# Kernel optimization log

Hardware: AMD Instinct MI355X
Metric: run time of the kernel (lower is better)

The kernel has to match this reference:

```python
import math
import functools
import jax
import jax.numpy as jnp
from jax import lax

D_MODEL = 1024
BATCH = 16
SEQ = 2048
DEPTH = 2

GRID_W = 64
CTX_LEN = 256
CHUNK = 64
EPS = 1e-6
N_MOD = 6

HY_WIDTH = D_MODEL // 4
HY_ORDER = 2
HY_SHORT = 3
HY_EMB = 33
HY_HIDDEN = 64
HY_FAST_DECAY = 0.3
HY_SLOW_DECAY = 1.5
HY_TARGET = 1e-2
GDN_HEADS = D_MODEL // 256
GDN_DK = 128
GDN_DV = 128
GDN_SHORT = 3
RET_HEADS = D_MODEL // 256
RET_DK = 64
RET_DV = 64
ROPE_BASE = 10000.0

MIX_WIDTH = HY_WIDTH + GDN_HEADS * GDN_DV + RET_HEADS * RET_DV
FFN_HIDDEN = ((8 * D_MODEL + 3 * 256 - 1) // (3 * 256)) * 256
IN_SIZES = (
    3 * HY_WIDTH,
    2 * GDN_HEADS * GDN_DK + GDN_HEADS * GDN_DV,
    GDN_HEADS * GDN_DV,
    2 * GDN_HEADS,
    2 * GDN_HEADS,
    RET_HEADS * RET_DK,
    RET_HEADS * RET_DK,
    RET_HEADS * RET_DV,
    RET_HEADS * RET_DV,
)
IN_WIDTH = sum(IN_SIZES)


def rmsnorm(x, g):
    xf = x.astype(jnp.float32)
    y = xf * lax.rsqrt(jnp.mean(xf * xf, axis=-1, keepdims=True) + EPS)
    return (y * g.astype(jnp.float32)).astype(x.dtype)


def modulate(h, shift, scale):
    return h * (1 + scale) + shift


def split_cols(p, sizes):
    parts, start = [], 0
    for s in sizes:
        parts.append(p[..., start:start + s])
        start += s
    return parts


def short_conv(x, w):
    k_w = w.shape[0]
    pad = k_w // 2
    L = x.shape[1]
    xp = jnp.pad(x, ((0, 0), (pad, pad), (0, 0)))
    return sum(xp[:, j:j + L] * w[j] for j in range(k_w))


def to_heads(t, n_heads, d_head):
    b, l, _ = t.shape
    return t.reshape(b, l, n_heads, d_head).transpose(0, 2, 1, 3).astype(jnp.float32)


def l2norm(x):
    return x * lax.rsqrt(jnp.sum(x * x, axis=-1, keepdims=True) + EPS)


def hyena_filters(L, lp):
    pos = jnp.arange(L, dtype=jnp.float32)
    t = jnp.linspace(0.0, 1.0, L, dtype=jnp.float32)
    bands = (HY_EMB - 1) // 2
    f = jnp.linspace(1e-4, bands - 1, bands, dtype=jnp.float32)
    ang = (2.0 * math.pi / L) * pos[:, None] * f[None, :]
    z = jnp.concatenate([t[:, None], jnp.cos(ang), -jnp.sin(ang)], axis=-1)
    h = jnp.sin(lp['hy_f_freq1'] * (z @ lp['hy_f_w1'] + lp['hy_f_b1']))
    h = jnp.sin(lp['hy_f_freq2'] * (h @ lp['hy_f_w2'] + lp['hy_f_b2']))
    h = (h @ lp['hy_f_w3']).astype(jnp.float32).reshape(L, HY_ORDER, 2, HY_WIDTH)
    max_decay = math.log(HY_TARGET) / HY_FAST_DECAY
    min_decay = math.log(HY_TARGET) / HY_SLOW_DECAY
    deltas = jnp.abs(jnp.linspace(min_decay, max_decay, HY_WIDTH, dtype=jnp.float32))
    window = jnp.exp(-t[:, None] * deltas[None, :])
    return h * window[:, None, None, :]


def two_sided_kernel(h_pos, h_neg):
    return jnp.concatenate([h_pos, jnp.zeros_like(h_pos[:1]), h_neg[:0:-1]], axis=0)


def long_conv(u, kern):
    L = u.shape[1]
    uf = jnp.fft.rfft(u, n=2 * L, axis=1)
    kf = jnp.fft.rfft(kern, axis=0)
    return jnp.fft.irfft(uf * kf[None], n=2 * L, axis=1)[:, :L]


def hyena_mixer(p, lp):
    L = p.shape[1]
    p = (short_conv(p, lp['hy_conv_w']) + lp['hy_conv_b']).astype(jnp.float32)
    v, x1, x2 = jnp.split(p, 3, axis=-1)
    h = hyena_filters(L, lp)
    bias_d = lp['hy_bias'].astype(jnp.float32)
    z = v
    for n, gate in enumerate((x1, x2)):
        kern = two_sided_kernel(h[:, n, 0], h[:, n, 1])
        z = gate * (long_conv(z, kern) + z * bias_d[n])
    return z


def gdn_prepare(qkv, a, b, lp):
    qkv = jax.nn.silu(short_conv(qkv, lp['gdn_conv_w']))
    q, k, v = split_cols(qkv, (GDN_HEADS * GDN_DK, GDN_HEADS * GDN_DK, GDN_HEADS * GDN_DV))
    q = l2norm(to_heads(q, GDN_HEADS, GDN_DK)) * (GDN_DK ** -0.5)
    k = l2norm(to_heads(k, GDN_HEADS, GDN_DK))
    v = to_heads(v, GDN_HEADS, GDN_DV)
    bsz, L, _ = a.shape
    a = a.astype(jnp.float32).reshape(bsz, L, 2, GDN_HEADS)
    b = b.astype(jnp.float32).reshape(bsz, L, 2, GDN_HEADS)
    a_log = lp['gdn_a_log'].astype(jnp.float32)
    dt_bias = lp['gdn_dt_bias'].astype(jnp.float32)
    g = -jnp.exp(a_log) * jax.nn.softplus(a + dt_bias)
    beta = jax.nn.sigmoid(b)
    return q, k, v, g.transpose(2, 0, 3, 1), beta.transpose(2, 0, 3, 1)


def gated_delta_chunk(q, k, v, g, beta, s0):
    bsz, nh, L, dk = q.shape
    dv = v.shape[-1]
    n = L // CHUNK
    if s0 is None:
        s0 = jnp.zeros((bsz, nh, dk, dv), jnp.float32)
    q, k, v = (t.reshape(bsz, nh, n, CHUNK, t.shape[-1]) for t in (q, k, v))
    g, beta = (t.reshape(bsz, nh, n, CHUNK) for t in (g, beta))
    gc = jnp.cumsum(g, axis=-1)
    idx = jnp.arange(CHUNK)
    incl = idx[:, None] >= idx[None, :]
    strict = idx[:, None] > idx[None, :]
    decay = jnp.exp(jnp.where(incl, gc[..., :, None] - gc[..., None, :], -jnp.inf))
    kb = k * beta[..., None]
    lmat = jnp.where(strict, jnp.einsum('bhncd,bhnsd->bhncs', kb, k) * decay, 0.0)
    eye = jnp.eye(CHUNK, dtype=jnp.float32)
    t_inv = lax.linalg.triangular_solve(eye + lmat, jnp.broadcast_to(eye, lmat.shape),
                                        left_side=True, lower=True, unit_diagonal=True)
    u = jnp.einsum('bhncs,bhnsv->bhncv', t_inv, v * beta[..., None])
    w = jnp.einsum('bhncs,bhnsd->bhncd', t_inv, kb * jnp.exp(gc)[..., None])
    attn = jnp.einsum('bhncd,bhnsd->bhncs', q, k) * decay
    qg = q * jnp.exp(gc)[..., None]
    kg = k * jnp.exp(gc[..., -1:] - gc)[..., None]
    glast = jnp.exp(gc[..., -1])

    def step(s, xs):
        u_n, w_n, attn_n, qg_n, kg_n, gl_n = xs
        v_new = u_n - jnp.einsum('bhck,bhkv->bhcv', w_n, s)
        o = jnp.einsum('bhck,bhkv->bhcv', qg_n, s) + jnp.einsum('bhcs,bhsv->bhcv', attn_n, v_new)
        s = s * gl_n[..., None, None] + jnp.einsum('bhck,bhcv->bhkv', kg_n, v_new)
        return s, o

    xs = tuple(jnp.moveaxis(t, 2, 0) for t in (u, w, attn, qg, kg, glast))
    s, o = lax.scan(step, s0, xs)
    return jnp.moveaxis(o, 0, 2).reshape(bsz, nh, L, dv), s


def axial_rope_angles(rows_n):
    row = jnp.repeat(jnp.arange(rows_n, dtype=jnp.float32), GRID_W)
    col = jnp.tile(jnp.arange(GRID_W, dtype=jnp.float32), rows_n)
    nf = RET_DK // 4
    inv = ROPE_BASE ** (-jnp.arange(nf, dtype=jnp.float32) / nf)
    ang = jnp.concatenate([row[:, None] * inv, col[:, None] * inv], axis=-1)
    return jnp.cos(ang), jnp.sin(ang)


def apply_rope(x, cos, sin):
    x1, x2 = jnp.split(x, 2, axis=-1)
    return jnp.concatenate([x1 * cos - x2 * sin, x1 * sin + x2 * cos], axis=-1)


def ret_prepare(q, k, v, rope):
    q = to_heads(q, RET_HEADS, RET_DK)
    k = to_heads(k, RET_HEADS, RET_DK) * (RET_DK ** -0.5)
    v = to_heads(v, RET_HEADS, RET_DV)
    if rope is not None:
        q, k = apply_rope(q, *rope), apply_rope(k, *rope)
    return q, k, v


def retention_chunk(q, k, v, s0, log_gamma):
    bsz, nh, L, dk = q.shape
    dv = v.shape[-1]
    n = L // CHUNK
    if s0 is None:
        s0 = jnp.zeros((bsz, nh, dk, dv), jnp.float32)
    q, k, v = (t.reshape(bsz, nh, n, CHUNK, t.shape[-1]) for t in (q, k, v))
    idx = jnp.arange(CHUNK, dtype=jnp.float32)
    rel = idx[:, None] - idx[None, :]
    dmat = jnp.exp(jnp.where(rel >= 0, rel * log_gamma[:, None, None], -jnp.inf))
    scores = jnp.einsum('bhncd,bhnsd->bhncs', q, k) * dmat[None, :, None]
    inner = jnp.einsum('bhncs,bhnsv->bhncv', scores, v)
    qd = q * jnp.exp((idx + 1.0)[None, :] * log_gamma[:, None])[None, :, None, :, None]
    kd = k * jnp.exp((CHUNK - 1.0 - idx)[None, :] * log_gamma[:, None])[None, :, None, :, None]
    g_chunk = jnp.exp(CHUNK * log_gamma)[None, :, None, None]

    def step(s, xs):
        qd_n, kd_n, v_n = xs
        o = jnp.einsum('bhck,bhkv->bhcv', qd_n, s)
        s = s * g_chunk + jnp.einsum('bhck,bhcv->bhkv', kd_n, v_n)
        return s, o

    xs = tuple(jnp.moveaxis(t, 2, 0) for t in (qd, kd, v))
    s, o_cross = lax.scan(step, s0, xs)
    o = inner + jnp.moveaxis(o_cross, 0, 2)
    return o.reshape(bsz, nh, L, dv), s


def prefix_scan(scan_fn, ctx_seq, lat_seq, reverse):
    if reverse:
        ctx_seq = tuple(jnp.flip(t, 2) for t in ctx_seq)
        lat_seq = tuple(jnp.flip(t, 2) for t in lat_seq)
    o_ctx, s_ctx = scan_fn(*ctx_seq, None)
    o_lat, _ = scan_fn(*lat_seq, s_ctx)
    if reverse:
        o_ctx, o_lat = jnp.flip(o_ctx, 2), jnp.flip(o_lat, 2)
    return o_ctx, o_lat


def gdn_output(o, z, norm_g):
    bsz, nh, L, dv = o.shape
    o = o.transpose(0, 2, 1, 3)
    z = z.astype(jnp.float32).reshape(bsz, L, nh, dv)
    y = o * lax.rsqrt(jnp.mean(o * o, axis=-1, keepdims=True) + EPS) * norm_g.astype(jnp.float32)
    return (y * jax.nn.silu(z)).reshape(bsz, L, nh * dv)


def ret_output(o, gate):
    bsz, nh, L, dv = o.shape
    o = o.transpose(0, 2, 1, 3)
    mu = jnp.mean(o, axis=-1, keepdims=True)
    var = jnp.mean(jnp.square(o - mu), axis=-1, keepdims=True)
    y = ((o - mu) * lax.rsqrt(var + EPS)).reshape(bsz, L, nh * dv)
    return y * jax.nn.silu(gate.astype(jnp.float32))


def token_mixers(h_lat, h_ctx, rope, lp, need_ctx):
    lat = split_cols(h_lat @ lp['w_in'], IN_SIZES)
    ctx = split_cols(h_ctx @ lp['w_in'], IN_SIZES)
# ... rest of the reference not shown
```

## Files before the change

### kernel.hip

```cpp
#include <hip/hip_runtime.h>
#include <hip/hip_cooperative_groups.h>
#include <cstdio>
#include <cstdint>
namespace cg = cooperative_groups;

#ifndef MK_MULTI
#define MK_MULTI 0
#endif

#ifndef PHM
#define PHM 0xFFFF
#endif
#ifndef DUP
#define DUP 0
#endif
#define LAS __attribute__((address_space(3)))
typedef unsigned short bf16_t;
typedef short bf16x8 __attribute__((ext_vector_type(8)));
typedef float f32x4 __attribute__((ext_vector_type(4)));
typedef unsigned u32x4 __attribute__((ext_vector_type(4)));
typedef unsigned u32x2 __attribute__((ext_vector_type(2)));

constexpr int DM = 1024, NB = 16, SEQ = 2048, CTXL = 256, NLAT = NB * SEQ, NCTX = NB * CTXL, NTOK = NLAT + NCTX;
constexpr int INW = 3856, FFH = 2816;
// ... 146 lines not shown
            PG8_STAGE(PG8_SB(1, 1), b3 + hstep, voffB);
            PG8_WAIT_V(6); PG8_BAR; PG8_MMA(1, 1, At, B1); PG8_BAR;
        }
        E(acc, cpm, cpn, csp, wr, wc, fr, fq);
        if (!has_next) break;
#pragma unroll
        for (int a = 0; a < 2; ++a)
#pragma unroll
            for (int b = 0; b < 2; ++b)
#pragma unroll
                for (int m = 0; m < 4; ++m)
#pragma unroll
                    for (int n = 0; n < 2; ++n) acc[a][b][m][n] = (f32x4){0.f, 0.f, 0.f, 0.f};
        cpm = npm; cpn = npn; ck0 = nk0; cnk = nnk; csp = nsp; cA = nA; cB = nB; ++ui;
    }
    PG8_WAIT_V(0);
    if (wr == 0) PG8_BAR;
    PG8_BAR;
}

struct EpiProj {
    static constexpr bool PERM = true;
    bf16_t* hyproj; bf16_t* proj; float* ab; bf16_t* halo;
    __device__ __forceinline__ void operator()(const f32x4 (&acc)[2][2][4][2], const int upm, const int upn, const int usplit, int wr, int wc, int fr, int fq) const {
        const int row0 = upm * BM + wr * 64 + fr;
#pragma unroll
        for (int ai = 0; ai < 2; ++ai)
#pragma unroll
            for (int m = 0; m < 4; ++m) {
                const size_t row = (size_t)(row0 + ai * HALF + m * 16);
#pragma unroll
                for (int bj = 0; bj < 2; ++bj) {
                    const f32x4 v0 = acc[ai][bj][m][0], v1 = acc[ai][bj][m][1];
                    const int col = upn * BM + bj * HALF + wc * 32 + 8 * fq;
                    if (upn == 15) {
                        if (bj == 0 && wc == 0 && fq < 2) { float* d = ab + row * 16 + 8 * fq; *(f32x4*)d = v0; *(f32x4*)(d + 4) = v1; }
                    } else {
                        u32x4 o; o.x = cvt_pk_bf16(v0[0], v0[1]); o.y = cvt_pk_bf16(v0[2], v0[3]); o.z = cvt_pk_bf16(v1[0], v1[1]); o.w = cvt_pk_bf16(v1[2], v1[3]);
                        bf16_t* d = (upn < 3) ? (hyproj + row * 768 + col) : (proj + row * 3072 + (col - 768));
                        *(u32x4*)d = o;
                        if (upn >= 3 && upn < 9) {
                            if (fr == 0 && m == 0) *(u32x4*)(halo + ((row >> 6) * 2) * 1536 + (col - 768)) = o;
                            if (fr == 15 && m == 3) *(u32x4*)(halo + ((row >> 6) * 2 + 1) * 1536 + (col - 768)) = o;
                        }
                    }
                }
            }
    }
};
struct EpiRes {
    static constexpr bool PERM = false;
    const float* src_lat; const float* src_ctx; float* dst_lat; float* dst_ctx; const float* gate;
    float* slab;
    __device__ __forceinline__ void operator()(const f32x4 (&acc)[2][2][4][2], const int upm, const int upn, const int usplit, int wr, int wc, int fr, int fq) const {
        const int row0 = upm * BM + wr * 64 + fr, col0 = upn * BM + wc * 32 + 4 * fq;
        if (usplit) {
            float* sl = slab + ((size_t)(usplit - 1) * NCTX + (row0 - NLAT)) * DM + col0;
#pragma unroll
            for (int ai = 0; ai < 2; ++ai)
#pragma unroll
                for (int m = 0; m < 4; ++m)
#pragma unroll
                    for (int bj = 0; bj < 2; ++bj)
#pragma unroll
                        for (int n = 0; n < 2; ++n) *(f32x4*)(sl + (size_t)(ai * HALF + m * 16) * DM + bj * HALF + n * 16) = acc[ai][bj][m][n];
            return;
        }
        const bool lat = upm * BM < NLAT; const int b = lat ? ((upm * BM) >> 11) : 16;
        const float* gp = gate + (size_t)b * 6144 + col0;
        f32x4 gv[2][2];
#pragma unroll
        for (int bj = 0; bj < 2; ++bj)
#pragma unroll
            for (int n = 0; n < 2; ++n) gv[bj][n] = *(const f32x4*)(gp + bj * HALF + n * 16);
        const float* sb = lat ? src_lat : src_ctx - (size_t)NLAT * DM; float* db = lat ? dst_lat : dst_ctx - (size_t)NLAT * DM;
#pragma unroll
        for (int ai = 0; ai < 2; ++ai)
#pragma unroll
            for (int mh = 0; mh < 2; ++mh) {
                f32x4 xv[2][2][2];
#pragma unroll
                for (int m = 0; m < 2; ++m)
#pragma unroll
                    for (int bj = 0; bj < 2; ++bj)
#pragma unroll
                        for (int n = 0; n < 2; ++n) xv[m][bj][n] = *(const f32x4*)(sb + (size_t)(row0 + ai * HALF + (mh * 2 + m) * 16) * DM + col0 + bj * HALF + n * 16);
                __builtin_amdgcn_sched_barrier(0);
#pragma unroll
                for (int m = 0; m < 2; ++m)
#pragma unroll
                    for (int bj = 0; bj < 2; ++bj)
#pragma unroll
                        for (int n = 0; n < 2; ++n) *(f32x4*)(db + (size_t)(row0 + ai * HALF + (mh * 2 + m) * 16) * DM + col0 + bj * HALF + n * 16) = xv[m][bj][n] + gv[bj][n] * acc[ai][bj][mh * 2 + m][n];
            }
    }
};
struct EpiSwiglu {
    static constexpr bool PERM = true;
    bf16_t* hid;
    __device__ __forceinline__ void operator()(const f32x4 (&acc)[2][2][4][2], const int upm, const int upn, const int usplit, int wr, int wc, int fr, int fq) const {
        const int row0 = upm * BM + wr * 64 + fr, col = upn * 128 + wc * 32 + 8 * fq;
#pragma unroll
        for (int ai = 0; ai < 2; ++ai)
#pragma unroll
            for (int m = 0; m < 4; ++m) {
                const size_t row = (size_t)(row0 + ai * HALF + m * 16);
                float r[8];
#pragma unroll
                for (int n = 0; n < 2; ++n)
#pragma unroll
                    for (int j = 0; j < 4; ++j) { const float gv = acc[ai][0][m][n][j], uv = acc[ai][1][m][n][j]; r[n * 4 + j] = gv * __builtin_amdgcn_rcpf(1.f + __expf(-gv)) * uv; }
                u32x4 o; o.x = cvt_pk_bf16(r[0], r[1]); o.y = cvt_pk_bf16(r[2], r[3]); o.z = cvt_pk_bf16(r[4], r[5]); o.w = cvt_pk_bf16(r[6], r[7]);
                *(u32x4*)(hid + row * FFH + col) = o;
            }
    }
};
}

__device__ __forceinline__ int wt_map(int mode, int n) {
    if (mode == 1) return n < 2816 ? n : (n < 2832 ? 3840 + (n - 2816) : n - 16);
    if (mode == 2) { const int j = n < FFH ? n : n - FFH; return (j >> 7) * 256 + (n < FFH ? 0 : 128) + (j & 127); }
    return n;
}
__device__ NOINL void prep_weights(const LAS Params* lp, int l, LAS unsigned char* lds, int first = 0) {
    Params p; LP(w_in); LP(w_out); LP(ffn_w_in); LP(ffn_w_out); LP(Wt_in); LP(Wt_out); LP(Wt_f1); LP(Wt_f2);
    const int tid = otid();
    const int I0 = 16 * 16, I1 = 16 * 4, I2 = 16 * 22, I3 = 44 * 4, NI = I0 + I1 + I2 + I3;
    const float* W; bf16_t* Wt; int K, N, mode, k0, n0;
    auto resolve = [&](int it) {
        int r = it;
        if (r < I0) { W = p.w_in + (size_t)l * DM * INW; K = DM; N = INW; Wt = p.Wt_in; mode = 1; }
        else if ((r -= I0) < I1) { W = p.w_out + (size_t)l * DM * DM; K = DM; N = DM; Wt = p.Wt_out; mode = 0; }
        else if ((r -= I1) < I2) { W = p.ffn_w_in + (size_t)l * DM * 2 * FFH; K = DM; N = 2 * FFH; Wt = p.Wt_f1; mode = 2; }
        else { r -= I2; W = p.ffn_w_out + (size_t)l * FFH * DM; K = FFH; N = DM; Wt = p.Wt_f2; mode = 0; }
        const int ntn = (N + 255) / 256; k0 = (r / ntn) * 64; n0 = (r % ntn) * 256;
    };
    f32x4 v[2][4];
    auto issue = [&]() {
#pragma unroll
        for (int pass = 0; pass < 2; ++pass)
#pragma unroll
            for (int q = 0; q < 4; ++q) {
                const int kk = pass * 32 + (tid >> 4), nn = q * 64 + (tid & 15) * 4;
                v[pass][q] = (n0 + nn < N) ? *(const f32x4*)(W + (size_t)(k0 + kk) * N + n0 + nn) : (f32x4){0.f, 0.f, 0.f, 0.f};
            }
    };
    int it = first + blockIdx.x, buf = 0;
    __syncthreads();
    if (it < NI) { resolve(it); issue(); }
    for (; it < NI; it += gridDim.x) {
        LAS bf16_t* ts = (LAS bf16_t*)(lds + buf * 36864);
#pragma unroll
        for (int pass = 0; pass < 2; ++pass)
#pragma unroll
            for (int q = 0; q < 4; ++q) {
                const int kk = pass * 32 + (tid >> 4), nn = q * 64 + (tid & 15) * 4;
                ts[(nn + 0) * 72 + kk] = f2bf(v[pass][q][0]); ts[(nn + 1) * 72 + kk] = f2bf(v[pass][q][1]); ts[(nn + 2) * 72 + kk] = f2bf(v[pass][q][2]); ts[(nn + 3) * 72 + kk] = f2bf(v[pass][q][3]);
            }
        const int nn = tid >> 1, k32 = (tid & 1) * 32;
        const bool ok = n0 + nn < N;
        bf16_t* d = Wt + (size_t)wt_map(mode, ok ? n0 + nn : 0) * K + k0 + k32;
        if (it + (int)gridDim.x < NI) { resolve(it + gridDim.x); issue(); }
        __syncthreads();
        if (ok) {
#pragma unroll
            for (int q = 0; q < 4; ++q) *(u32x4*)(d + q * 8) = *(const LAS u32x4*)(ts + nn * 72 + k32 + q * 8);
        }
        buf ^= 1;
    }
    u32x4 z = {0u, 0u, 0u, 0u};
    for (size_t i = (size_t)blockIdx.x * 512 + tid; i < (size_t)240 * DM / 8; i += (size_t)gridDim.x * 512) *(u32x4*)(p.Wt_in + (size_t)3856 * DM + i * 8) = z;
}
__device__ NOINL void prep_mod(const LAS Params* lp, LAS unsigned char* lds) {
    Params p; LP(c); LP(c_ctx); LP(mod_w); LP(mod_b); LP(modbuf);
    LAS float* sc = (LAS float*)lds;
    LAS float* red = (LAS float*)(lds + 17 * 1024 * 4);
    const int tid = otid(), w = tid >> 6, lane = tid & 63;
    bool have = false;
    for (int it = blockIdx.x; it < 2 * 96; it += gridDim.x) {
        const int l = it / 96, n0 = (it % 96) * 64;
        __syncthreads();
        if (!have) { for (int i = tid; i < 17 * 1024; i += 512) { const float v = i < 16 * 1024 ? p.c[i] : p.c_ctx[i - 16 * 1024]; sc[i] = siluf(v); } have = true; __syncthreads(); }
        float acc[17];
#pragma unroll
        for (int r = 0; r < 17; ++r) acc[r] = 0.f;
        const float* wp = p.mod_w + (size_t)l * DM * 6144 + n0 + lane;
#pragma unroll 4
        for (int k = w * 128; k < w * 128 + 128; k += 4) {
            const float w0 = wp[(size_t)k * 6144], w1 = wp[(size_t)(k + 1) * 6144], w2 = wp[(size_t)(k + 2) * 6144], w3 = wp[(size_t)(k + 3) * 6144];
#pragma unroll
            for (int r = 0; r < 17; ++r) { const f32x4 sv = *(const LAS f32x4*)(sc + r * 1024 + k); acc[r] += sv[0] * w0 + sv[1] * w1 + sv[2] * w2 + sv[3] * w3; }
        }
#pragma unroll
        for (int r = 0; r < 17; ++r) red[(w * 17 + r) * 64 + lane] = acc[r];
        __syncthreads();
        for (int i = tid; i < 17 * 64; i += 512) {
            const int r = i >> 6, nn = i & 63; float s = p.mod_b[l * 6144 + n0 + nn];
#pragma unroll
            for (int ww = 0; ww < 8; ++ww) s += red[(ww * 17 + r) * 64 + nn];
            p.modbuf[((size_t)l * 17 + r) * 6144 + n0 + nn] = s;
// ... 7 lines not shown
    LAS float* h2 = h1 + 8 * 64;
    const int tid = otid();
    const float* w1 = p.hy_f_w1 + l * 33 * 64; const float* b1 = p.hy_f_b1 + l * 64; const float* f1 = p.hy_f_freq1 + l * 64;
    const float* w2 = p.hy_f_w2 + l * 64 * 64; const float* b2 = p.hy_f_b2 + l * 64; const float* f2 = p.hy_f_freq2 + l * 64;
    const float* w3 = p.hy_f_w3 + (size_t)l * 64 * 1024;
    const int nit = with_ctx ? 288 : 256;
    for (int it = (blockIdx.x + 64) % gridDim.x; it < nit; it += gridDim.x) {
        const bool isc = it >= 256; const int L = isc ? CTXL : SEQ; const int p0 = (isc ? it - 256 : it) * 8;
        bf16_t* F = isc ? p.Fc : p.Fl;
        __syncthreads();
        if (tid < 264) {
            const int pp = tid / 33, e = tid % 33; const float pos = (float)(p0 + pp);
            float v;
            if (e == 0) v = pos / (float)(L - 1);
            else { const int k = (e - 1) & 15; const float fk = 1e-4f + (float)k * ((15.f - 1e-4f) / 15.f); const float ang = (6.283185307179586f / (float)L) * pos * fk; v = e <= 16 ? cosf(ang) : -sinf(ang); }
            zz[pp * 33 + e] = v;
        }
        __syncthreads();
        { const int pp = tid >> 6, j = tid & 63; float s = b1[j];
#pragma unroll 3
          for (int e = 0; e < 33; ++e) s += zz[pp * 33 + e] * w1[e * 64 + j];
          h1[pp * 64 + j] = sinf(f1[j] * s); }
        __syncthreads();
        { const int pp = tid >> 6, j = tid & 63; float s = b2[j];
#pragma unroll 4
          for (int e = 0; e < 64; ++e) s += h1[pp * 64 + e] * w2[e * 64 + j];
          h2[pp * 64 + j] = sinf(f2[j] * s); }
        __syncthreads();
#pragma unroll 1
        for (int cc = 0; cc < 2; ++cc) {
            const int col = tid + cc * 512;
            float acc[8];
#pragma unroll
            for (int pp = 0; pp < 8; ++pp) acc[pp] = 0.f;
#pragma unroll 4
            for (int j = 0; j < 64; ++j) { const float wv = w3[j * 1024 + col];
#pragma unroll
                for (int pp = 0; pp < 8; ++pp) acc[pp] += h2[pp * 64 + j] * wv; }
            const int order = col >> 9, side = (col >> 8) & 1, c = col & 255;
            const float delta = 3.0701134573253945f + (float)c * ((15.350567286626973f - 3.0701134573253945f) / 255.f);
            bf16_t* Fr = F + ((size_t)order * 256 + c) * (2 * L);
#pragma unroll
            for (int pp = 0; pp < 8; ++pp) {
                const int pos = p0 + pp; const float tpos = (float)pos / (float)(L - 1);
                const float v = acc[pp] * __expf(-tpos * delta);
                if (side == 0) Fr[L - pos] = f2bf(v);
                else if (pos > 0) Fr[L + pos] = f2bf(v);
                else Fr[0] = 0;
            }
        }
    }
}

__device__ NOINL void norm_mod_phase(const float* lat, const float* ctxp, int nrows, const float* g, const float* mod  , int si, bf16_t* hb,
                                     const float* slab = nullptr  , const float* sgate = nullptr  , float* wb = nullptr  ) {
    const int tid = otid(), w = tid >> 6, lane = tid & 63;
    const int stride = gridDim.x * 8;
    for (int row = blockIdx.x * 8 + w; row < nrows; row += 2 * stride) {
        f32x4 v[2][4]; float ss[2] = {0.f, 0.f}; int rows[2] = {row, row + stride};
#pragma unroll
        for (int u = 0; u < 2; ++u) {
            if (rows[u] < nrows) {
                const bool il = rows[u] < NLAT;
                const float* xr = il ? lat + (size_t)rows[u] * DM : ctxp + (size_t)(rows[u] - NLAT) * DM;
#pragma unroll
                for (int j = 0; j < 4; ++j) v[u][j] = *(const f32x4*)(xr + 4 * lane + 256 * j);
                if (!il && slab) {
                    const size_t ro = (size_t)(rows[u] - NLAT) * DM;
#pragma unroll
                    for (int j = 0; j < 4; ++j) {
                        const int c = 4 * lane + 256 * j;
                        const f32x4 s0 = *(const f32x4*)(slab + ro + c), s1 = *(const f32x4*)(slab + (size_t)NCTX * DM + ro + c), s2 = *(const f32x4*)(slab + (size_t)2 * NCTX * DM + ro + c), s3 = *(const f32x4*)(slab + (size_t)3 * NCTX * DM + ro + c);
                        v[u][j] += *(const f32x4*)(sgate + c) * ((s0 + s1) + (s2 + s3));
                        if (wb) *(f32x4*)(wb + ro + c) = v[u][j];
                    }
                }
            }
        }
#pragma unroll
        for (int u = 0; u < 2; ++u) {
            if (rows[u] < nrows) {
#pragma unroll
                for (int j = 0; j < 4; ++j) ss[u] += v[u][j][0] * v[u][j][0] + v[u][j][1] * v[u][j][1] + v[u][j][2] * v[u][j][2] + v[u][j][3] * v[u][j][3];
                const float inv = rsqrtf(wave_sum(ss[u]) * (1.f / DM) + 1e-6f);
                const int b = rows[u] < NLAT ? (rows[u] >> 11) : 16;
                const float* sh = mod + (size_t)b * 6144 + si * 1024; const float* scp = sh + 1024;
#pragma unroll
                for (int j = 0; j < 4; ++j) {
                    const int c = 4 * lane + 256 * j;
                    const f32x4 gv = *(const f32x4*)(g + c), sv = *(const f32x4*)(scp + c), hv = *(const f32x4*)(sh + c);
                    float o[4];
#pragma unroll
                    for (int e = 0; e < 4; ++e) o[e] = v[u][j][e] * inv * gv[e] * (1.f + sv[e]) + hv[e];
                    u32x2 pk; pk.x = pk2(o[0], o[1]); pk.y = pk2(o[2], o[3]);
                    *(u32x2*)(hb + (size_t)rows[u] * DM + c) = pk;
                }
            }
        }
    }
}
__device__ NOINL void final_norm_phase(float* xo, const float* g) {
    const int tid = otid(), w = tid >> 6, lane = tid & 63;
    for (int row = blockIdx.x * 8 + w; row < NLAT; row += gridDim.x * 8) {
        float* xr = xo + (size_t)row * DM;
        f32x4 v[4]; float ss = 0.f;
#pragma unroll
        for (int j = 0; j < 4; ++j) { v[j] = *(const f32x4*)(xr + 4 * lane + 256 * j); ss += v[j][0] * v[j][0] + v[j][1] * v[j][1] + v[j][2] * v[j][2] + v[j][3] * v[j][3]; }
        const float inv = rsqrtf(wave_sum(ss) * (1.f / DM) + 1e-6f);
#pragma unroll
        for (int j = 0; j < 4; ++j) { const int c = 4 * lane + 256 * j; const f32x4 gv = *(const f32x4*)(g + c); *(f32x4*)(xr + c) = v[j] * inv * gv; }
    }
// ... 499 lines not shown
    const int tid = otid(), w = tid >> 6, lane = tid & 63, fr = lane & 15, fq = lane >> 4;
    const bf16_t* Fg = (L == SEQ ? p.Fl : p.Fc);
    const bf16_t* hT = (L == SEQ ? p.hyT : p.hyTc);
    bf16_t* hO = (L == SEQ ? p.hyO : p.hyOc);
    const float bias0 = p.hy_bias[l * 512 + c], bias1 = p.hy_bias[l * 512 + 256 + c];
    __syncthreads();
    for (int i = tid; i < 16 * L / 8; i += 512) { const int bb = i / (L / 8), s8 = (i % (L / 8)) * 8; *(LAS u32x4*)(lds + UOFF + bb * USB + s8 * 2) = *(const u32x4*)(hT + ((size_t)c * NB + bb) * L + s8); }
    const int e0 = 8 * fq - fr + L - 16 * (w * NTB + NTB - 1);
    const int abase = (e0 & 7) * FSB + 16 * (e0 >> 3);
    for (int order = 0; order < 2; ++order) {
        const bf16_t* Fr = Fg + ((size_t)order * 256 + c) * (2 * L);
        for (int i = tid; i < 2 * L + 8; i += 512) {
            const bf16_t v = i < 2 * L ? Fr[i] : (bf16_t)0;
#pragma unroll
            for (int r = 0; r < 8; ++r) if (i - r >= 0) *(LAS bf16_t*)(lds + r * FSB + (i - r) * 2) = v;
        }
        if (tid < 64) { const int r = tid >> 3, k = tid & 7; if (k < r) *(LAS bf16_t*)(lds + r * FSB + (2 * L + 8 - 1 - k) * 2) = 0; }
        __syncthreads();
        f32x4 acc[NTB];
#pragma unroll
        for (int a = 0; a < NTB; ++a) acc[a] = (f32x4){0.f, 0.f, 0.f, 0.f};
#pragma unroll 1
        for (int sb = 0; sb < NS; sb += 4) {
            bf16x8 Bf[4];
#pragma unroll
            for (int u = 0; u < 4; ++u) Bf[u] = *(const LAS bf16x8*)(lds + UOFF + fr * USB + (sb + u) * 64 + fq * 16);
            bf16x8 Af[NTB + 6];
#pragma unroll
            for (int k = 0; k < NTB + 6; ++k) Af[k] = *(const LAS bf16x8*)(lds + abase + sb * 64 + k * 32);
#pragma unroll
            for (int a = 0; a < NTB; ++a)
#pragma unroll
                for (int u = 0; u < 4; ++u) acc[a] = MFMA16(Af[NTB - 1 - a + 2 * u], Bf[u], acc[a]);
        }
        __syncthreads();
        const bf16_t* gT = hT + ((size_t)((order + 1) * 256 + c) * NB + fr) * L;
#pragma unroll
        for (int a = 0; a < NTB; ++a) {
            const int t = 16 * (w * NTB + a) + 4 * fq;
            const u32x2 gv = *(const u32x2*)(gT + t);
            LAS u32x2* up = (LAS u32x2*)(lds + UOFF + fr * USB + t * 2);
            const u32x2 uv = *up;
            const float bias = order == 0 ? bias0 : bias1;
            const float r0 = bflo(gv.x) * (acc[a][0] + bflo(uv.x) * bias), r1 = bfhi(gv.x) * (acc[a][1] + bfhi(uv.x) * bias);
            const float r2 = bflo(gv.y) * (acc[a][2] + bflo(uv.y) * bias), r3 = bfhi(gv.y) * (acc[a][3] + bfhi(uv.y) * bias);
            u32x2 pk; pk.x = pk2(r0, r1); pk.y = pk2(r2, r3);
            if (order == 0) *up = pk;
            else *(u32x2*)(hO + ((size_t)c * NB + fr) * L + t) = pk;
        }
        __syncthreads();
    }
}

__device__ NOINL void wt_in_item(const LAS Params* lp, int l, int item, LAS unsigned char* lds) {
    Params p; LP(w_in); LP(Wt_in);
    const int tid = otid(), k0 = (item >> 4) * 64, n0 = (item & 15) * 256;
    const float* W = p.w_in + (size_t)l * DM * INW;
    LAS bf16_t* ts = (LAS bf16_t*)lds;
    __syncthreads();
    f32x4 v[2][4];
#pragma unroll
    for (int pass = 0; pass < 2; ++pass)
#pragma unroll
        for (int q = 0; q < 4; ++q) {
            const int kk = pass * 32 + (tid >> 4), nn = q * 64 + (tid & 15) * 4;
            v[pass][q] = (n0 + nn < INW) ? *(const f32x4*)(W + (size_t)(k0 + kk) * INW + n0 + nn) : (f32x4){0.f, 0.f, 0.f, 0.f};
        }
#pragma unroll
    for (int pass = 0; pass < 2; ++pass)
#pragma unroll
        for (int q = 0; q < 4; ++q) {
            const int kk = pass * 32 + (tid >> 4), nn = q * 64 + (tid & 15) * 4;
            ts[(nn + 0) * 72 + kk] = f2bf(v[pass][q][0]); ts[(nn + 1) * 72 + kk] = f2bf(v[pass][q][1]); ts[(nn + 2) * 72 + kk] = f2bf(v[pass][q][2]); ts[(nn + 3) * 72 + kk] = f2bf(v[pass][q][3]);
        }
    __syncthreads();
    const int nn = tid >> 1, k32 = (tid & 1) * 32;
    if (n0 + nn < INW) {
        bf16_t* d = p.Wt_in + (size_t)wt_map(1, n0 + nn) * DM + k0 + k32;
#pragma unroll
        for (int q = 0; q < 4; ++q) *(u32x4*)(d + q * 8) = *(const LAS u32x4*)(ts + nn * 72 + k32 + q * 8);
    }
}

__device__ __forceinline__ void mixer_phase(const LAS Params* lp, int l, int rp, LAS unsigned char* lds, const XcdBarrier& xb) {
    const bool ctxo = (l == 0);
    const int nq = 64 + 256 + (ctxo ? 256 + 256 : 0);
    unsigned* ctr = uni(lp->ctl) + 3584 + 64 * l + 16 * rp;
    LAS int* slot = (LAS int*)(lds + PARAM_OFF + 512);
#ifdef SERIAL_MIX
    for (int r = 0; r < SERIAL_MIX; ++r) { for (int it = blockIdx.x; it < 128; it += gridDim.x) chain_item<0>(lp, l, it, ctxo, lds); xcd_barrier(xb); }
#else
    for (int it = blockIdx.x; it < 128; it += gridDim.x) chain_item<0>(lp, l, it, ctxo, lds);
#endif
#ifndef NOQ
    for (;;) {
        __syncthreads();
        if (threadIdx.x == 0) *slot = (int)atomicAdd(ctr, 1u);
        __syncthreads();
        const int it = *slot;
        if (it >= nq) break;
        if (it < 64) chain_item<1>(lp, l, it, ctxo, lds);
        else if (it < 320) hyena_item<SEQ>(lp, l, it - 64, lds);
        else if (it < 576) hyena_item<CTXL>(lp, l, it - 320, lds);
        else wt_in_item(lp, 1, it - 576, lds);
    }
#endif
}

__device__ NOINL void combine_phase(const LAS Params* lp, int l, LAS unsigned char* lds) {
    Params p; LP(gdn_norm_g); LP(hyO); LP(hyOc); LP(hbuf); LP(hyproj); LP(proj);
    LAS bf16_t* ts = (LAS bf16_t*)lds;
    const int tid = otid(), w = tid >> 6, lane = tid & 63;
    const int ntt = (l == 0 ? NTOK : NLAT) / 64;
    float ng8[8];
#pragma unroll
    for (int e = 0; e < 8; ++e) ng8[e] = p.gdn_norm_g[l * 128 + (lane & 15) * 8 + e];
    for (int tt = blockIdx.x; tt < ntt; tt += gridDim.x) {
        const int row0 = tt * 64; const bool il = row0 < NLAT; const int L = il ? SEQ : CTXL;
        const int b = il ? row0 / SEQ : (row0 - NLAT) / CTXL, t0 = il ? row0 % SEQ : (row0 - NLAT) % CTXL;
        const bf16_t* hT = il ? p.hyO : p.hyOc;
        __syncthreads();
        {
            const int ch = tid >> 1, hf = tid & 1;
            const bf16_t* src = hT + ((size_t)ch * NB + b) * L + t0 + hf * 32;
#pragma unroll
            for (int q = 0; q < 4; ++q) {
                const u32x4 v = *(const u32x4*)(src + q * 8);
                const unsigned uu[4] = {v.x, v.y, v.z, v.w};
#pragma unroll
                for (int e = 0; e < 4; ++e) { const int tk = hf * 32 + q * 8 + 2 * e; ts[tk * 264 + ch] = (bf16_t)(uu[e] & 0xFFFFu); ts[(tk + 1) * 264 + ch] = (bf16_t)(uu[e] >> 16); }
            }
        }
        __syncthreads();
        {
            const int tk = tid >> 3, seg = (tid & 7) * 32;
#pragma unroll
            for (int q = 0; q < 4; ++q) *(u32x4*)(p.hbuf + (size_t)(row0 + tk) * DM + seg + q * 8) = *(const LAS u32x4*)(ts + tk * 264 + seg + q * 8);
        }
#pragma unroll
        for (int i = 0; i < 8; ++i) {
            const size_t row = (size_t)(row0 + 8 * w + i);
            float of[8], ob[8], zz[8];
            unpack8(*(const u32x4*)(p.hbuf + row * DM + 256 + lane * 8), of); unpack8(*(const u32x4*)(p.hyproj + row * 768 + lane * 8), ob); unpack8(*(const u32x4*)(p.proj + row * 3072 + 1536 + lane * 8), zz);
            float ss = 0.f;
#pragma unroll
            for (int e = 0; e < 8; ++e) { of[e] += ob[e]; ss += of[e] * of[e]; }
            ss += __shfl_xor(ss, 1); ss += __shfl_xor(ss, 2); ss += __shfl_xor(ss, 4); ss += __shfl_xor(ss, 8);
            const float inv = rsqrtf(ss * (1.f / 128.f) + 1e-6f);
            float o[8];
#pragma unroll
            for (int e = 0; e < 8; ++e) o[e] = of[e] * inv * ng8[e] * siluf(zz[e]);
            u32x4 pk; pk.x = pk2(o[0], o[1]); pk.y = pk2(o[2], o[3]); pk.z = pk2(o[4], o[5]); pk.w = pk2(o[6], o[7]);
            *(u32x4*)(p.hbuf + row * DM + 256 + lane * 8) = pk;
        }
#pragma unroll
        for (int i = 0; i < 4; ++i) {
            const size_t row = (size_t)(row0 + 8 * w + 2 * i + (lane >> 5)); const int l32 = lane & 31;
            float of[8], ob[8], gg[8];
            unpack8(*(const u32x4*)(p.hbuf + row * DM + 768 + l32 * 8), of); unpack8(*(const u32x4*)(p.hyproj + row * 768 + 512 + l32 * 8), ob); unpack8(*(const u32x4*)(p.proj + row * 3072 + 2816 + l32 * 8), gg);
            float s1 = 0.f;
#pragma unroll
            for (int e = 0; e < 8; ++e) { of[e] += ob[e]; s1 += of[e]; }
            s1 += __shfl_xor(s1, 1); s1 += __shfl_xor(s1, 2); s1 += __shfl_xor(s1, 4);
            const float mu = s1 * (1.f / 64.f); float s2 = 0.f;
#pragma unroll
            for (int e = 0; e < 8; ++e) { of[e] -= mu; s2 += of[e] * of[e]; }
            s2 += __shfl_xor(s2, 1); s2 += __shfl_xor(s2, 2); s2 += __shfl_xor(s2, 4);
            const float inv = rsqrtf(s2 * (1.f / 64.f) + 1e-6f);
            float o[8];
#pragma unroll
            for (int e = 0; e < 8; ++e) o[e] = of[e] * inv * siluf(gg[e]);
            u32x4 pk; pk.x = pk2(o[0], o[1]); pk.y = pk2(o[2], o[3]); pk.z = pk2(o[4], o[5]); pk.w = pk2(o[6], o[7]);
            *(u32x4*)(p.hbuf + row * DM + 768 + l32 * 8) = pk;
        }
    }
}

__device__ NOINL void gemm_in_phase(const LAS Params* lp, LAS unsigned char* lds) {
    Params p; LP(hbuf); LP(Wt_in); LP(hyproj); LP(proj); LP(ab); LP(halo);
    pg8::StaticOrder S; S.init(NTOK, 4096, DM, gridDim.x, blockIdx.x); pg8::EpiProj E{p.hyproj, p.proj, p.ab, p.halo};
    pg8::gemm_phase(lds, pg8::Gemm{p.hbuf, p.Wt_in, NTOK, 4096, DM}, S, E);
}
__device__ NOINL void gemm_out_phase(const LAS Params* lp, int l, LAS unsigned char* lds) {
    Params p; LP(hbuf); LP(Wt_out); LP(x); LP(ctx); LP(out); LP(ctx_x); LP(modbuf); LP(hyT);
    const bool tail = (l == 0) && gridDim.x == 256;
    const int Mf = (l == 0 && !tail) ? NTOK : NLAT;
    pg8::StaticOrder S; S.init(Mf, DM, DM, gridDim.x, blockIdx.x, tail ? 1 : 0);
    pg8::EpiRes E{l == 0 ? p.x : p.out, l == 0 ? p.ctx : p.ctx_x, p.out, p.ctx_x, p.modbuf + (size_t)l * 17 * 6144 + 2 * 1024, (float*)p.hyT};
    pg8::gemm_phase(lds, pg8::Gemm{p.hbuf, p.Wt_out, Mf, DM, DM}, S, E);
}
__device__ NOINL void gemm_f1_phase(const LAS Params* lp, int l, LAS unsigned char* lds) {
    Params p; LP(hbuf); LP(Wt_f1); LP(proj);
    const int Mf = l == 0 ? NTOK : NLAT;
    pg8::StaticOrder S; S.init(Mf, 2 * FFH, DM, gridDim.x, blockIdx.x); pg8::EpiSwiglu E{p.proj};
    pg8::gemm_phase(lds, pg8::Gemm{p.hbuf, p.Wt_f1, Mf, 2 * FFH, DM}, S, E);
}
__device__ NOINL void gemm_f2_phase(const LAS Params* lp, int l, LAS unsigned char* lds) {
    Params p; LP(proj); LP(Wt_f2); LP(out); LP(ctx_x); LP(modbuf); LP(hyT);
    const bool tail = (l == 0) && gridDim.x == 256;
    const int Mf = (l == 0 && !tail) ? NTOK : NLAT;
    pg8::StaticOrder S; S.init(Mf, DM, FFH, gridDim.x, blockIdx.x, tail ? 1 : 0);
    pg8::EpiRes E{p.out, p.ctx_x, p.out, p.ctx_x, p.modbuf + (size_t)l * 17 * 6144 + 5 * 1024, (float*)p.hyT};
    pg8::gemm_phase(lds, pg8::Gemm{p.proj, p.Wt_f2, Mf, DM, FFH}, S, E);
}

__global__ void __launch_bounds__(512) mega_fwd(Params p) {
    extern __shared__ __attribute__((aligned(16))) unsigned char smem_raw[];
    LAS unsigned char* lds = (LAS unsigned char*)smem_raw;
    int ph = 0;
#if MK_MULTI
#define SEAM()
#define RUN (ph >= (int)p.ph_lo && ph < (int)p.ph_hi)
#else
    cg::grid_group grid = cg::this_grid();
    volatile LAS unsigned* xst = (volatile LAS unsigned*)(lds + PARAM_OFF + 520);
    if (threadIdx.x == 0) { xst[0] = 0u; xst[1] = 0u; }
    __syncthreads();
    const XcdBarrier xb = xcd_barrier_post(p.ctl, xst);
#define SEAM() do { if (p.ph_lo == 0x7fffffffLL) grid.sync(); else xcd_barrier(xb); } while (0)
#define RUN true
#endif
    LAS Params* lp = (LAS Params*)(lds + PARAM_OFF);
    if (threadIdx.x == 0) {
#pragma unroll
        for (int i = 0; i < (int)(sizeof(Params) / 8); ++i) ((LAS unsigned long long*)lp)[i] = ((const unsigned long long*)&p)[i];
    }
    __syncthreads();
    for (int rp = 0; rp < ((DUP & 1) ? 2 : 1); ++rp) { if (rp) xcd_barrier(xb); if (RUN && (PHM & 1)) { prep_mod(lp, lds); prep_weights(lp, 0, lds); prep_filters(lp, 0, true, lds); prep_rope(lp); } }
    ++ph; SEAM();
    const bool tailk = gridDim.x == 256;
#pragma unroll 1
    for (int l = 0; l < 2; ++l) {
        const float* xl = l == 0 ? p.x : p.out; const float* xc = l == 0 ? p.ctx : p.ctx_x;
        const float* mod = p.modbuf + (size_t)l * 17 * 6144;
        const int Mf = l == 0 ? NTOK : NLAT;
        if (DUP & 2) { norm_mod_phase(xl, xc, NTOK, p.norm1_g + l * DM, mod, 0, p.hbuf); xcd_barrier(xb); }
        if (RUN && (PHM & 2)) {
            if (l == 1 && tailk) norm_mod_phase(xl, xc, NTOK, p.norm1_g + l * DM, mod, 0, p.hbuf, (const float*)p.hyT, p.modbuf + 16 * 6144 + 5 * 1024, nullptr);
            else norm_mod_phase(xl, xc, NTOK, p.norm1_g + l * DM, mod, 0, p.hbuf);
            if (l == 1) { prep_weights(lp, 1, lds, 256); prep_filters(lp, 1, false, lds); }
        }
        ++ph; SEAM();
        for (int rp = 0; rp < ((DUP & 4) ? 2 : 1); ++rp) { if (rp) xcd_barrier(xb); if (RUN && (PHM & 4)) gemm_in_phase(lp, lds); }
        ++ph; SEAM();
        for (int rp = 0; rp < ((DUP & 8) ? 2 : 1); ++rp) { if (rp) xcd_barrier(xb); if (RUN && (PHM & 8)) h1_phase(lp, l, l == 0, lds); }
        if (RUN) qkvn_phase(lp, l, lds);
        ++ph; SEAM();
        for (int rp = 0; rp < ((DUP & 16) ? 2 : 1); ++rp) { if (rp) xcd_barrier(xb); if (RUN && (PHM & 16)) g1_phase(lp, l, lds); }
        ++ph; SEAM();
        for (int rp = 0; rp < ((DUP & 32) ? 2 : 1); ++rp) { if (rp) xcd_barrier(xb); if (RUN && (PHM & 32)) mixer_phase(lp, l, rp, lds, xb); }
        ++ph; SEAM();
        if (RUN && (PHM & 64)) combine_phase(lp, l, lds);
        ++ph; SEAM();
        if (RUN && (PHM & 128)) gemm_out_phase(lp, l, lds);
        ++ph; SEAM();
        if (RUN && (PHM & 256)) {
            if (l == 0 && tailk) norm_mod_phase(p.out, p.ctx, Mf, p.norm2_g + l * DM, mod, 3, p.hbuf, (const float*)p.hyT, mod + 16 * 6144 + 2 * 1024, p.ctx_x);
            else norm_mod_phase(p.out, p.ctx_x, Mf, p.norm2_g + l * DM, mod, 3, p.hbuf);
        }
        ++ph; SEAM();
        for (int rp = 0; rp < ((DUP & 512) ? 2 : 1); ++rp) { if (rp) xcd_barrier(xb); if (RUN && (PHM & 512)) gemm_f1_phase(lp, l, lds); }
        ++ph; SEAM();
        if (RUN && (PHM & 1024)) gemm_f2_phase(lp, l, lds);
        ++ph; SEAM();
    }
    if (DUP & 64) { for (int i = 0; i < 20; ++i) xcd_barrier(xb); }
    if (RUN && (PHM & 2048)) final_norm_phase(p.out, p.final_norm_g);
}
constexpr int N_PHASES = 1 + 2 * 10 + 1;

extern "C" void kernel_launch(void* const* d_in, const int* in_sizes, int n_in, void* d_out, int out_size, void* d_ws, size_t ws_size, hipStream_t stream) {
    static int grid = 0;
    if (grid == 0) {
        int dev = 0, cus = 0, per_cu = 0;
        hipGetDevice(&dev);
        hipDeviceGetAttribute(&cus, hipDeviceAttributeMultiprocessorCount, dev);
        if (hipFuncSetAttribute((const void*)mega_fwd, hipFuncAttributeMaxDynamicSharedMemorySize, LDS_BYTES) != hipSuccess) { fprintf(stderr, "kernel_launch: hipFuncSetAttribute failed\n"); grid = -1; return; }
        if (hipOccupancyMaxActiveBlocksPerMultiprocessor(&per_cu, (const void*)mega_fwd, 512, LDS_BYTES) != hipSuccess || per_cu < 1) { fprintf(stderr, "kernel_launch: occupancy query gave %d\n", per_cu); per_cu = 1; }
        (void)hipGetLastError();
        grid = cus * per_cu;
    }
    if (grid < 0) return;
    Params p{};
    const float** pin = (const float**)&p.x;
    for (int i = 0; i < 28; ++i) pin[i] = (const float*)d_in[i];
    p.out = (float*)d_out;
    unsigned char* ws = (unsigned char*)d_ws; size_t off = 0;
    auto take = [&](size_t bytes) { unsigned char* r = ws + off; off += (bytes + 255) & ~(size_t)255; return r; };
    p.modbuf = (float*)take((size_t)2 * 17 * 6144 * 4);
    p.Fl = (bf16_t*)take((size_t)2 * 256 * 4096 * 2);
    p.Fc = (bf16_t*)take((size_t)2 * 256 * 512 * 2);
    p.Wt_in = (bf16_t*)take((size_t)4096 * DM * 2);
    p.Wt_out = (bf16_t*)take((size_t)DM * DM * 2);
    p.Wt_f1 = (bf16_t*)take((size_t)2 * FFH * DM * 2);
    p.Wt_f2 = (bf16_t*)take((size_t)DM * FFH * 2);
    p.ctx_x = (float*)take((size_t)NCTX * DM * 4);
    p.hbuf = (bf16_t*)take((size_t)NTOK * DM * 2);
    p.ab = (float*)take((size_t)NTOK * 16 * 4);
    p.hyproj = (bf16_t*)take((size_t)NTOK * 768 * 2);
    p.proj = (bf16_t*)take((size_t)NTOK * 3072 * 2);
    p.hyT = (bf16_t*)take((size_t)768 * NB * SEQ * 2);
    p.hyTc = (bf16_t*)take((size_t)768 * NB * CTXL * 2);
    p.Tbuf = (bf16_t*)take((size_t)4608 * 4096 * 2);
    p.hyO = (bf16_t*)take((size_t)256 * NB * SEQ * 2);
    p.hyOc = (bf16_t*)take((size_t)256 * NB * CTXL * 2);
    p.halo = (bf16_t*)take((size_t)576 * 2 * 1536 * 2);
    p.ropeT = (float*)take((size_t)SEQ * 32 * 2 * 4);
    p.ctl = (unsigned*)take(16384);
    p.gcbuf = (float*)take((size_t)4608 * 192 * 4);
    if (off > ws_size) { fprintf(stderr, "kernel_launch: workspace too small: need %zu, have %zu\n", off, ws_size); return; }
    if (hipMemsetAsync(p.ctl, 0, 16384, stream) != hipSuccess) { fprintf(stderr, "kernel_launch: memset failed\n"); return; }
// ... 10 lines not shown
```

Before: 3.317 ms.

## Emit bf16 residual copy in GEMM epilogues to feed cheaper norm phases

The residual epilogues of the output and FFN-down GEMMs now also write a bf16 copy of the latent residual stream, into the proj buffer or hbuf. The following RMSNorm+modulate phase reads that half-width copy for latent rows, and the fp32 path handles only the context rows. The goal is to cut memory traffic in the norm phases. Weight transposition for layer 1 is also moved out of the mixer work queue back into prep_weights. The norm statistics are now computed from bf16-rounded values, which adds a small precision loss, and the epilogues gain extra stores.

After: 3.290 ms. No clear change (-0.8%).

```diff
diff --git a/kernel.hip b/kernel.hip
--- a/kernel.hip
+++ b/kernel.hip
@@ -222,6 +222,7 @@
     static constexpr bool PERM = false;
     const float* src_lat; const float* src_ctx; float* dst_lat; float* dst_ctx; const float* gate;
     float* slab;
+    bf16_t* xb;
     __device__ __forceinline__ void operator()(const f32x4 (&acc)[2][2][4][2], const int upm, const int upn, const int usplit, int wr, int wc, int fr, int fq) const {
         const int row0 = upm * BM + wr * 64 + fr, col0 = upn * BM + wc * 32 + 4 * fq;
         if (usplit) {
@@ -261,7 +262,12 @@
 #pragma unroll
                     for (int bj = 0; bj < 2; ++bj)
 #pragma unroll
-                        for (int n = 0; n < 2; ++n) *(f32x4*)(db + (size_t)(row0 + ai * HALF + (mh * 2 + m) * 16) * DM + col0 + bj * HALF + n * 16) = xv[m][bj][n] + gv[bj][n] * acc[ai][bj][mh * 2 + m][n];
+                        for (int n = 0; n < 2; ++n) {
+                            const size_t o = (size_t)(row0 + ai * HALF + (mh * 2 + m) * 16) * DM + col0 + bj * HALF + n * 16;
+                            const f32x4 r = xv[m][bj][n] + gv[bj][n] * acc[ai][bj][mh * 2 + m][n];
+                            *(f32x4*)(db + o) = r;
+                            if (xb && lat) { u32x2 pk; pk.x = pk2(r[0], r[1]); pk.y = pk2(r[2], r[3]); *(u32x2*)(xb + o) = pk; }
+                        }
             }
     }
 };
@@ -292,7 +298,7 @@
     if (mode == 2) { const int j = n < FFH ? n : n - FFH; return (j >> 7) * 256 + (n < FFH ? 0 : 128) + (j & 127); }
     return n;
 }
-__device__ NOINL void prep_weights(const LAS Params* lp, int l, LAS unsigned char* lds, int first = 0) {
+__device__ NOINL void prep_weights(const LAS Params* lp, int l, LAS unsigned char* lds) {
     Params p; LP(w_in); LP(w_out); LP(ffn_w_in); LP(ffn_w_out); LP(Wt_in); LP(Wt_out); LP(Wt_f1); LP(Wt_f2);
     const int tid = otid();
     const int I0 = 16 * 16, I1 = 16 * 4, I2 = 16 * 22, I3 = 44 * 4, NI = I0 + I1 + I2 + I3;
@@ -315,7 +321,7 @@
                 v[pass][q] = (n0 + nn < N) ? *(const f32x4*)(W + (size_t)(k0 + kk) * N + n0 + nn) : (f32x4){0.f, 0.f, 0.f, 0.f};
             }
     };
-    int it = first + blockIdx.x, buf = 0;
+    int it = blockIdx.x, buf = 0;
     __syncthreads();
     if (it < NI) { resolve(it); issue(); }
     for (; it < NI; it += gridDim.x) {
@@ -429,11 +435,48 @@
     }
 }
 
-__device__ NOINL void norm_mod_phase(const float* lat, const float* ctxp, int nrows, const float* g, const float* mod  , int si, bf16_t* hb,
-                                     const float* slab = nullptr  , const float* sgate = nullptr  , float* wb = nullptr  ) {
+__device__ NOINL void norm_mod_bf_phase(const bf16_t* xb, int nrows, const float* g, const float* mod  , int si, bf16_t* hb) {
     const int tid = otid(), w = tid >> 6, lane = tid & 63;
     const int stride = gridDim.x * 8;
     for (int row = blockIdx.x * 8 + w; row < nrows; row += 2 * stride) {
+        u32x4 q[2][2]; int rows[2] = {row, row + stride};
+#pragma unroll
+        for (int u = 0; u < 2; ++u)
+            if (rows[u] < nrows) {
+#pragma unroll
+                for (int j = 0; j < 2; ++j) q[u][j] = *(const u32x4*)(xb + (size_t)rows[u] * DM + 8 * lane + 512 * j);
+            }
+#pragma unroll
+        for (int u = 0; u < 2; ++u)
+            if (rows[u] < nrows) {
+                float v[2][8]; float ss = 0.f;
+#pragma unroll
+                for (int j = 0; j < 2; ++j) { unpack8(q[u][j], v[j]);
+#pragma unroll
+                    for (int e = 0; e < 8; ++e) ss += v[j][e] * v[j][e]; }
+                const float inv = rsqrtf(wave_sum(ss) * (1.f / DM) + 1e-6f);
+                const float* sh = mod + (size_t)(rows[u] >> 11) * 6144 + si * 1024; const float* scp = sh + 1024;
+#pragma unroll
+                for (int j = 0; j < 2; ++j) {
+                    const int c = 8 * lane + 512 * j;
+                    float o[8];
+#pragma unroll
+                    for (int h4 = 0; h4 < 2; ++h4) {
+                        const f32x4 gv = *(const f32x4*)(g + c + 4 * h4), sv = *(const f32x4*)(scp + c + 4 * h4), hv = *(const f32x4*)(sh + c + 4 * h4);
+#pragma unroll
+                        for (int e = 0; e < 4; ++e) o[4 * h4 + e] = v[j][4 * h4 + e] * inv * gv[e] * (1.f + sv[e]) + hv[e];
+                    }
+                    u32x4 pk; pk.x = pk2(o[0], o[1]); pk.y = pk2(o[2], o[3]); pk.z = pk2(o[4], o[5]); pk.w = pk2(o[6], o[7]);
+                    *(u32x4*)(hb + (size_t)rows[u] * DM + c) = pk;
+                }
+            }
+    }
+}
+__device__ NOINL void norm_mod_phase(const float* lat, const float* ctxp, int nrows, const float* g, const float* mod  , int si, bf16_t* hb,
+                                     const float* slab = nullptr  , const float* sgate = nullptr  , float* wb = nullptr  , int first = 0) {
+    const int tid = otid(), w = tid >> 6, lane = tid & 63;
+    const int stride = gridDim.x * 8;
+    for (int row = first + blockIdx.x * 8 + w; row < nrows; row += 2 * stride) {
         f32x4 v[2][4]; float ss[2] = {0.f, 0.f}; int rows[2] = {row, row + stride};
 #pragma unroll
         for (int u = 0; u < 2; ++u) {
@@ -1039,39 +1082,9 @@
     }
 }
 
-__device__ NOINL void wt_in_item(const LAS Params* lp, int l, int item, LAS unsigned char* lds) {
-    Params p; LP(w_in); LP(Wt_in);
-    const int tid = otid(), k0 = (item >> 4) * 64, n0 = (item & 15) * 256;
-    const float* W = p.w_in + (size_t)l * DM * INW;
-    LAS bf16_t* ts = (LAS bf16_t*)lds;
-    __syncthreads();
-    f32x4 v[2][4];
-#pragma unroll
-    for (int pass = 0; pass < 2; ++pass)
-#pragma unroll
-        for (int q = 0; q < 4; ++q) {
-            const int kk = pass * 32 + (tid >> 4), nn = q * 64 + (tid & 15) * 4;
-            v[pass][q] = (n0 + nn < INW) ? *(const f32x4*)(W + (size_t)(k0 + kk) * INW + n0 + nn) : (f32x4){0.f, 0.f, 0.f, 0.f};
-        }
-#pragma unroll
-    for (int pass = 0; pass < 2; ++pass)
-#pragma unroll
-        for (int q = 0; q < 4; ++q) {
-            const int kk = pass * 32 + (tid >> 4), nn = q * 64 + (tid & 15) * 4;
-            ts[(nn + 0) * 72 + kk] = f2bf(v[pass][q][0]); ts[(nn + 1) * 72 + kk] = f2bf(v[pass][q][1]); ts[(nn + 2) * 72 + kk] = f2bf(v[pass][q][2]); ts[(nn + 3) * 72 + kk] = f2bf(v[pass][q][3]);
-        }
-    __syncthreads();
-    const int nn = tid >> 1, k32 = (tid & 1) * 32;
-    if (n0 + nn < INW) {
-        bf16_t* d = p.Wt_in + (size_t)wt_map(1, n0 + nn) * DM + k0 + k32;
-#pragma unroll
-        for (int q = 0; q < 4; ++q) *(u32x4*)(d + q * 8) = *(const LAS u32x4*)(ts + nn * 72 + k32 + q * 8);
-    }
-}
-
 __device__ __forceinline__ void mixer_phase(const LAS Params* lp, int l, int rp, LAS unsigned char* lds, const XcdBarrier& xb) {
     const bool ctxo = (l == 0);
-    const int nq = 64 + 256 + (ctxo ? 256 + 256 : 0);
+    const int nq = 64 + 256 + (ctxo ? 256 : 0);
     unsigned* ctr = uni(lp->ctl) + 3584 + 64 * l + 16 * rp;
     LAS int* slot = (LAS int*)(lds + PARAM_OFF + 512);
 #ifdef SERIAL_MIX
@@ -1088,8 +1101,7 @@
         if (it >= nq) break;
         if (it < 64) chain_item<1>(lp, l, it, ctxo, lds);
         else if (it < 320) hyena_item<SEQ>(lp, l, it - 64, lds);
-        else if (it < 576) hyena_item<CTXL>(lp, l, it - 320, lds);
-        else wt_in_item(lp, 1, it - 576, lds);
+        else hyena_item<CTXL>(lp, l, it - 320, lds);
     }
 #endif
 }
@@ -1169,11 +1181,11 @@
     pg8::gemm_phase(lds, pg8::Gemm{p.hbuf, p.Wt_in, NTOK, 4096, DM}, S, E);
 }
 __device__ NOINL void gemm_out_phase(const LAS Params* lp, int l, LAS unsigned char* lds) {
-    Params p; LP(hbuf); LP(Wt_out); LP(x); LP(ctx); LP(out); LP(ctx_x); LP(modbuf); LP(hyT);
+    Params p; LP(hbuf); LP(Wt_out); LP(x); LP(ctx); LP(out); LP(ctx_x); LP(modbuf); LP(hyT); LP(proj);
     const bool tail = (l == 0) && gridDim.x == 256;
     const int Mf = (l == 0 && !tail) ? NTOK : NLAT;
     pg8::StaticOrder S; S.init(Mf, DM, DM, gridDim.x, blockIdx.x, tail ? 1 : 0);
-    pg8::EpiRes E{l == 0 ? p.x : p.out, l == 0 ? p.ctx : p.ctx_x, p.out, p.ctx_x, p.modbuf + (size_t)l * 17 * 6144 + 2 * 1024, (float*)p.hyT};
+    pg8::EpiRes E{l == 0 ? p.x : p.out, l == 0 ? p.ctx : p.ctx_x, p.out, p.ctx_x, p.modbuf + (size_t)l * 17 * 6144 + 2 * 1024, (float*)p.hyT, p.proj};
     pg8::gemm_phase(lds, pg8::Gemm{p.hbuf, p.Wt_out, Mf, DM, DM}, S, E);
 }
 __device__ NOINL void gemm_f1_phase(const LAS Params* lp, int l, LAS unsigned char* lds) {
@@ -1183,11 +1195,11 @@
     pg8::gemm_phase(lds, pg8::Gemm{p.hbuf, p.Wt_f1, Mf, 2 * FFH, DM}, S, E);
 }
 __device__ NOINL void gemm_f2_phase(const LAS Params* lp, int l, LAS unsigned char* lds) {
-    Params p; LP(proj); LP(Wt_f2); LP(out); LP(ctx_x); LP(modbuf); LP(hyT);
+    Params p; LP(proj); LP(Wt_f2); LP(out); LP(ctx_x); LP(modbuf); LP(hyT); LP(hbuf);
     const bool tail = (l == 0) && gridDim.x == 256;
     const int Mf = (l == 0 && !tail) ? NTOK : NLAT;
     pg8::StaticOrder S; S.init(Mf, DM, FFH, gridDim.x, blockIdx.x, tail ? 1 : 0);
-    pg8::EpiRes E{p.out, p.ctx_x, p.out, p.ctx_x, p.modbuf + (size_t)l * 17 * 6144 + 5 * 1024, (float*)p.hyT};
+    pg8::EpiRes E{p.out, p.ctx_x, p.out, p.ctx_x, p.modbuf + (size_t)l * 17 * 6144 + 5 * 1024, (float*)p.hyT, l == 0 ? p.hbuf : (bf16_t*)nullptr};
     pg8::gemm_phase(lds, pg8::Gemm{p.proj, p.Wt_f2, Mf, DM, FFH}, S, E);
 }
 
@@ -1223,9 +1235,12 @@
         const int Mf = l == 0 ? NTOK : NLAT;
         if (DUP & 2) { norm_mod_phase(xl, xc, NTOK, p.norm1_g + l * DM, mod, 0, p.hbuf); xcd_barrier(xb); }
         if (RUN && (PHM & 2)) {
-            if (l == 1 && tailk) norm_mod_phase(xl, xc, NTOK, p.norm1_g + l * DM, mod, 0, p.hbuf, (const float*)p.hyT, p.modbuf + 16 * 6144 + 5 * 1024, nullptr);
-            else norm_mod_phase(xl, xc, NTOK, p.norm1_g + l * DM, mod, 0, p.hbuf);
-            if (l == 1) { prep_weights(lp, 1, lds, 256); prep_filters(lp, 1, false, lds); }
+            if (l == 1) {
+                norm_mod_bf_phase(p.hbuf, NLAT, p.norm1_g + l * DM, mod, 0, p.hbuf);
+                if (tailk) norm_mod_phase(xl, xc, NTOK, p.norm1_g + l * DM, mod, 0, p.hbuf, (const float*)p.hyT, p.modbuf + 16 * 6144 + 5 * 1024, nullptr, NLAT);
+                else norm_mod_phase(xl, xc, NTOK, p.norm1_g + l * DM, mod, 0, p.hbuf, nullptr, nullptr, nullptr, NLAT);
+            } else norm_mod_phase(xl, xc, NTOK, p.norm1_g + l * DM, mod, 0, p.hbuf);
+            if (l == 1) { prep_weights(lp, 1, lds); prep_filters(lp, 1, false, lds); }
         }
         ++ph; SEAM();
         for (int rp = 0; rp < ((DUP & 4) ? 2 : 1); ++rp) { if (rp) xcd_barrier(xb); if (RUN && (PHM & 4)) gemm_in_phase(lp, lds); }
@@ -1242,8 +1257,11 @@
         if (RUN && (PHM & 128)) gemm_out_phase(lp, l, lds);
         ++ph; SEAM();
         if (RUN && (PHM & 256)) {
-            if (l == 0 && tailk) norm_mod_phase(p.out, p.ctx, Mf, p.norm2_g + l * DM, mod, 3, p.hbuf, (const float*)p.hyT, mod + 16 * 6144 + 2 * 1024, p.ctx_x);
-            else norm_mod_phase(p.out, p.ctx_x, Mf, p.norm2_g + l * DM, mod, 3, p.hbuf);
+            norm_mod_bf_phase(p.proj, NLAT, p.norm2_g + l * DM, mod, 3, p.hbuf);
+            if (l == 0) {
+                if (tailk) norm_mod_phase(p.out, p.ctx, Mf, p.norm2_g + l * DM, mod, 3, p.hbuf, (const float*)p.hyT, mod + 16 * 6144 + 2 * 1024, p.ctx_x, NLAT);
+                else norm_mod_phase(p.out, p.ctx_x, Mf, p.norm2_g + l * DM, mod, 3, p.hbuf, nullptr, nullptr, nullptr, NLAT);
+            }
         }
         ++ph; SEAM();
         for (int rp = 0; rp < ((DUP & 512) ? 2 : 1); ++rp) { if (rp) xcd_barrier(xb); if (RUN && (PHM & 512)) gemm_f1_phase(lp, l, lds); }
```
